# Kernel tuning notes

Hardware: AMD Instinct MI355X
Metric: run time of the kernel (lower is better)

The kernel has to match this reference:

```python
import jax, jax.numpy as jnp
from jax import lax
import numpy as np


D_MODEL = 1024
BATCH = 16
SEQ = 2048
DEPTH = 1

CHUNK = 64
Q_BLOCK = 128
MLA_HEADS = 8
QK_NOPE_DIM = 64
QK_ROPE_DIM = 32
V_HEAD_DIM = 64
Q_LORA_RANK = 256
KV_LORA_RANK = 128
ATTN_WIDTH = MLA_HEADS * V_HEAD_DIM
CONV_WIDTH = D_MODEL - ATTN_WIDTH
CONV_GROUPS = 8
SHORT_CONV_K = 3
D_FF = 2816
FFN_CONV_K = 3
ROPE_THETA = 10000.0
RMS_EPS = 1e-6
LN_EPS = 1e-5
DEEPNORM_ALPHA = (2.0 * DEPTH) ** 0.25
DEEPNORM_BETA = (8.0 * DEPTH) ** -0.25
IN_PROJ_WIDTH = Q_LORA_RANK + KV_LORA_RANK + QK_ROPE_DIM + 3 * CONV_WIDTH


def layer_norm(x, g=None, b=None):
    xf = x.astype(jnp.float32)
    mu = jnp.mean(xf, axis=-1, keepdims=True)
    var = jnp.mean(jnp.square(xf - mu), axis=-1, keepdims=True)
    y = (xf - mu) * lax.rsqrt(var + LN_EPS)
    if g is not None:
        y = y * g.astype(jnp.float32) + b.astype(jnp.float32)
    return y.astype(x.dtype)


def rms_norm(x, g):
    xf = x.astype(jnp.float32)
    y = xf * lax.rsqrt(jnp.mean(jnp.square(xf), axis=-1, keepdims=True) + RMS_EPS)
    return (y * g.astype(jnp.float32)).astype(x.dtype)


def group_rms_norm(y, n_groups, g):
    B, S, W = y.shape
    yf = y.reshape(B, S, n_groups, W // n_groups).astype(jnp.float32)
    yf = yf * lax.rsqrt(jnp.mean(jnp.square(yf), axis=-1, keepdims=True) + RMS_EPS)
    return (yf.reshape(B, S, W) * g.astype(jnp.float32)).astype(y.dtype)


def rope_cos_sin(positions, dim, dtype):
    inv_freq = ROPE_THETA ** (-jnp.arange(0, dim, 2, dtype=jnp.float32) / dim)
    ang = positions.astype(jnp.float32)[..., None] * inv_freq
    return jnp.cos(ang).astype(dtype), jnp.sin(ang).astype(dtype)


def apply_rope(x, cos, sin):
    x1, x2 = jnp.split(x, 2, axis=-1)
    return jnp.concatenate([x1 * cos - x2 * sin, x2 * cos + x1 * sin], axis=-1)


def causal_dwconv(u, w, b):
    K = w.shape[0]
    S = u.shape[1]
    up = jnp.pad(u, ((0, 0), (K - 1, 0), (0, 0)))
    y = b
    for k in range(K):
        y = y + w[k] * up[:, k:k + S]
    return y


def chunk_causal_mla_attention(q_nope, q_rope, k_nope, k_rope, v):
    B, S, H, _ = q_nope.shape
    nb = S // Q_BLOCK
    scale = (QK_NOPE_DIM + QK_ROPE_DIM) ** -0.5
    key_chunk = jnp.arange(S) // CHUNK

    def to_blocks(t):
        return t.reshape((B, nb, Q_BLOCK) + t.shape[2:]).swapaxes(0, 1)

    def block(args):
        qn, qr, bi = args
        s = (jnp.einsum('bqhd,bkhd->bhqk', qn, k_nope)
             + jnp.einsum('bqhr,bkr->bhqk', qr, k_rope)).astype(jnp.float32) * scale
        q_chunk = (bi * Q_BLOCK + jnp.arange(Q_BLOCK)) // CHUNK
        allowed = key_chunk[None, :] <= q_chunk[:, None]
        s = jnp.where(allowed[None, None], s, -1e30)
        p = jax.nn.softmax(s, axis=-1).astype(v.dtype)
        return jnp.einsum('bhqk,bkhd->bqhd', p, v)

    out = lax.map(block, (to_blocks(q_nope), to_blocks(q_rope), jnp.arange(nb)))
    return out.swapaxes(0, 1).reshape(B, S, H * V_HEAD_DIM)


def hybrid_mixer(h, cos, sin, w_in, q_norm_g, w_q_up, kv_norm_g, w_kv_up,
                 conv_w, conv_b, out_norm_g, w_out):
    B, S, _ = h.shape
    proj = h @ w_in
    splits = np.cumsum([Q_LORA_RANK, KV_LORA_RANK, QK_ROPE_DIM, CONV_WIDTH, CONV_WIDTH]).tolist()
    c_q, c_kv, k_rope_raw, gate_b, gate_c, conv_v = jnp.split(proj, splits, axis=-1)

    q = (rms_norm(c_q, q_norm_g) @ w_q_up).reshape(B, S, MLA_HEADS, QK_NOPE_DIM + QK_ROPE_DIM)
    q_nope, q_rope = q[..., :QK_NOPE_DIM], q[..., QK_NOPE_DIM:]
    q_rope = apply_rope(q_rope, cos[:, :, None, :], sin[:, :, None, :])
    kv = (rms_norm(c_kv, kv_norm_g) @ w_kv_up).reshape(B, S, MLA_HEADS, QK_NOPE_DIM + V_HEAD_DIM)
    k_nope, v = kv[..., :QK_NOPE_DIM], kv[..., QK_NOPE_DIM:]
    k_rope = apply_rope(k_rope_raw, cos, sin)
    y_attn = chunk_causal_mla_attention(q_nope, q_rope, k_nope, k_rope, v)

    y_conv = gate_b * causal_dwconv(gate_c * conv_v, conv_w, conv_b)

    y = jnp.concatenate([group_rms_norm(y_attn, MLA_HEADS, out_norm_g[:ATTN_WIDTH]),
                         group_rms_norm(y_conv, CONV_GROUPS, out_norm_g[ATTN_WIDTH:])], axis=-1)
    return y @ w_out


def conv_ffn(h, w_up, ffn_conv_w, ffn_conv_b, w_down):
    u = causal_dwconv(h @ w_up, ffn_conv_w, ffn_conv_b)
    g, val = jnp.split(u, 2, axis=-1)
    return (jax.nn.silu(g) * val) @ w_down


def setup_inputs(seed: int = 0) -> dict:
    key = jax.random.key(seed)
    ks = jax.random.split(key, 24)
    L, D = DEPTH, D_MODEL

    def nrm(k, shape, scale):
        return jax.random.normal(k, shape, jnp.float32) * scale

    def gain(k, shape):
        return 1.0 + 0.02 * jax.random.normal(k, shape, jnp.float32)

    offsets = jax.random.randint(ks[2], (BATCH,), 0, 4096, dtype=jnp.int32)
    positions = offsets[:, None] + jnp.arange(SEQ, dtype=jnp.int32)[None, :]
    return {
        'x': nrm(ks[0], (BATCH, SEQ, D), 1.0),
        'c': nrm(ks[1], (BATCH, D), 1.0),
        'positions': positions,
        'w_ada': nrm(ks[3], (L, D, 6 * D), D ** -0.5),
        'b_ada': nrm(ks[4], (L, 6 * D), 0.02),
        'w_in': nrm(ks[5], (L, D, IN_PROJ_WIDTH), D ** -0.5),
        'q_norm_g': gain(ks[6], (L, Q_LORA_RANK)),
        'w_q_up': nrm(ks[7], (L, Q_LORA_RANK, MLA_HEADS * (QK_NOPE_DIM + QK_ROPE_DIM)), Q_LORA_RANK ** -0.5),
        'kv_norm_g': gain(ks[8], (L, KV_LORA_RANK)),
        'w_kv_up': nrm(ks[9], (L, KV_LORA_RANK, MLA_HEADS * (QK_NOPE_DIM + V_HEAD_DIM)), KV_LORA_RANK ** -0.5),
        'conv_w': nrm(ks[10], (L, SHORT_CONV_K, CONV_WIDTH), SHORT_CONV_K ** -0.5),
        'conv_b': nrm(ks[11], (L, CONV_WIDTH), 0.02),
        'out_norm_g': gain(ks[12], (L, D)),
        'w_out': nrm(ks[13], (L, D, D), D ** -0.5 * DEEPNORM_BETA),
        'ln1_g': gain(ks[14], (L, D)),
        'ln1_b': nrm(ks[15], (L, D), 0.02),
        'w_up': nrm(ks[16], (L, D, 2 * D_FF), D ** -0.5),
        'ffn_conv_w': nrm(ks[17], (L, FFN_CONV_K, 2 * D_FF), FFN_CONV_K ** -0.5),
        'ffn_conv_b': nrm(ks[18], (L, 2 * D_FF), 0.02),
        'w_down': nrm(ks[19], (L, D_FF, D), D_FF ** -0.5 * DEEPNORM_BETA),
        'ln2_g': gain(ks[20], (L, D)),
        'ln2_b': nrm(ks[21], (L, D), 0.02),
    }


def reference(x, c, positions, w_ada, b_ada, w_in, q_norm_g, w_q_up, kv_norm_g, w_kv_up,
              conv_w, conv_b, out_norm_g, w_out, ln1_g, ln1_b, w_up, ffn_conv_w, ffn_conv_b,
              w_down, ln2_g, ln2_b):
    cos, sin = rope_cos_sin(positions, QK_ROPE_DIM, x.dtype)
    c_act = jax.nn.silu(c)
    for l in range(DEPTH):
        mod = c_act @ w_ada[l] + b_ada[l]
        shift_m, scale_m, gate_m, shift_f, scale_f, gate_f = [m[:, None, :] for m in jnp.split(mod, 6, axis=-1)]
        h = layer_norm(x) * (1.0 + scale_m) + shift_m
        mix = hybrid_mixer(h, cos, sin, w_in[l], q_norm_g[l], w_q_up[l], kv_norm_g[l], w_kv_up[l],
                           conv_w[l], conv_b[l], out_norm_g[l], w_out[l])
        x = layer_norm(DEEPNORM_ALPHA * x + gate_m * mix, ln1_g[l], ln1_b[l])
        h = layer_norm(x) * (1.0 + scale_f) + shift_f
        ff = conv_ffn(h, w_up[l], ffn_conv_w[l], ffn_conv_b[l], w_down[l])
        x = layer_norm(DEEPNORM_ALPHA * x + gate_f * ff, ln2_g[l], ln2_b[l])
    return x
```

## Files before the change

kernel.hip:

```cpp
#include <hip/hip_runtime.h>
#include <cstdio>
#include <cstdint>

#define LAS __attribute__((address_space(3)))
#define GAS __attribute__((address_space(1)))
typedef unsigned short bf16_t;
typedef short bf16x8 __attribute__((ext_vector_type(8)));
typedef short s16x4 __attribute__((ext_vector_type(4)));
typedef float f32x4 __attribute__((ext_vector_type(4)));
typedef float f32x2 __attribute__((ext_vector_type(2)));
typedef float f32x16 __attribute__((ext_vector_type(16)));
typedef unsigned u32x4 __attribute__((ext_vector_type(4)));
typedef unsigned u32x2 __attribute__((ext_vector_type(2)));
typedef GAS unsigned gu32;

#ifndef MK_N_LAUNCHES
#define MK_N_LAUNCHES 1
#endif

constexpr int D = 1024, NB = 16, SEQ = 2048, T = NB * SEQ, NH = 8, DFF = 2816, UPW = 2 * DFF;
constexpr int PW = 2048;
constexpr int QW = 768, INW = 1952;
constexpr float ALPHA = 1.189207115002721f;
constexpr float QSCALE = 0.10206207261596575f * 1.4426950408889634f;
// ... 48 lines not shown
struct Unit { int pm, pn; };
struct Gemm { const bf16_t* A; int lda; const bf16_t* Bt; int M, N, K; };

struct StaticOrder {
    int nM, nN, nwg, G, c;
    __device__ void init(int M, int N, int G_, int c_) { nM = M / BM; nN = N / BM; nwg = nM * nN; G = G_; c = c_; }
    __device__ bool next(int i, Unit& u) const {
        const long L = (long)i * G + c; if (L >= nwg) return false;
        int wgid = (int)L; { const int q = nwg / NXCD, r = nwg % NXCD, xcd = wgid % NXCD, off = wgid / NXCD; wgid = (xcd < r ? xcd * (q + 1) : r * (q + 1) + (xcd - r) * q) + off; }
        const int nig = WGM * nN, gid = wgid / nig, fm = gid * WGM, gsz = (nM - fm) < WGM ? (nM - fm) : WGM;
        u.pm = fm + ((wgid % nig) % gsz); u.pn = (wgid % nig) / gsz; return true;
    }
};

template <class Epi, bool ALIGN_EPI>
__device__ __forceinline__ void gemm_phase(LAS unsigned char* lds, const Gemm g, const StaticOrder& S, const Epi& E) {
    int tid = threadIdx.x; asm volatile("" : "+v"(tid));
    const int wid = __builtin_amdgcn_readfirstlane(tid >> 6), lane = tid & 63, wr = wid >> 2, wc = wid & 3, fr = lane & 15, fq = lane >> 4;
    const int K = g.K, nt = K / BK;
    unsigned voffA[2], voffB[2];
#pragma unroll
    for (int i = 0; i < 2; ++i) { int R, C; stage_rc(tid * 16 + i * 8192, R, C);
        voffA[i] = (unsigned)(R * g.lda + C) * 2u; voffB[i] = (unsigned)(R * K + C) * 2u; }
    const size_t kstep = (size_t)(BK * 2);
    const size_t hstepA = (size_t)HALF * g.lda * 2, hstepB = (size_t)HALF * K * 2;
    const size_t tstepA = 2 * hstepA, tstepB = 2 * hstepB;
    const unsigned ldsw = (unsigned)wid * 1024u;
    const int aoff = lds_byte(wr * 64 + fr, fq * 8), boff = lds_byte(wc * 32 + fr, fq * 8);
#define PG8_SA(b, h) (((b) * 2 + (h)) * HTB)
#define PG8_SB(b, h) ((4 + (b) * 2 + (h)) * HTB)
#define PG8_STAGE(bufoff, gbase, voff) do { _Pragma("unroll") for (int _i = 0; _i < 2; ++_i) \
        __builtin_amdgcn_global_load_lds((const unsigned*)((const char*)(gbase) + (voff)[_i]), (LAS unsigned*)(lds + (bufoff) + ldsw + _i * 8192), 16, 0, 0); } while (0)
#define PG8_LDA(dst, b, h) do { _Pragma("unroll") for (int m = 0; m < 4; ++m) _Pragma("unroll") for (int k = 0; k < 2; ++k) dst[m][k] = *(const LAS bf16x8*)(lds + PG8_SA(b, h) + aoff + m * 2048 + k * 1024); } while (0)
#define PG8_LDB(dst, b, h) do { _Pragma("unroll") for (int n = 0; n < 2; ++n) _Pragma("unroll") for (int k = 0; k < 2; ++k) dst[n][k] = *(const LAS bf16x8*)(lds + PG8_SB(b, h) + boff + n * 2048 + k * 1024); } while (0)
#define PG8_MMA(ai, bj, At, Bt) do { __builtin_amdgcn_s_setprio(1); _Pragma("unroll") for (int m = 0; m < 4; ++m) _Pragma("unroll") for (int n = 0; n < 2; ++n) _Pragma("unroll") for (int k = 0; k < 2; ++k) \
        acc[ai][bj][m][n] = __builtin_amdgcn_mfma_f32_16x16x32_bf16(Bt[n][k], At[m][k], acc[ai][bj][m][n], 0, 0, 0); __builtin_amdgcn_s_setprio(0); } while (0)
#define PG8_WAIT_V(n) asm volatile("s_waitcnt vmcnt(" #n ")" ::: "memory")
#define PG8_WAIT_L(n) asm volatile("s_waitcnt lgkmcnt(" #n ")" ::: "memory")
#define PG8_BAR __builtin_amdgcn_s_barrier()
#define PG8_SCHED __builtin_amdgcn_sched_barrier(0)
    Unit cur, nxt; int ui = 0;
    if (!S.next(0, cur)) return;
    f32x4 acc[2][2][4][2];
#pragma unroll
    for (int a = 0; a < 2; ++a)
#pragma unroll
        for (int b = 0; b < 2; ++b)
#pragma unroll
            for (int m = 0; m < 4; ++m)
#pragma unroll
                for (int n = 0; n < 2; ++n) acc[a][b][m][n] = (f32x4){0.f, 0.f, 0.f, 0.f};
    bf16x8 At[4][2], B0[2][2], B1[2][2];
    const char* cA = (const char*)g.A + (size_t)cur.pm * tstepA; const char* cB = (const char*)g.Bt + (size_t)cur.pn * tstepB;
    PG8_STAGE(PG8_SB(0, 0), cB, voffB); PG8_STAGE(PG8_SB(0, 1), cB + hstepB, voffB); PG8_STAGE(PG8_SA(0, 0), cA, voffA); PG8_STAGE(PG8_SA(0, 1), cA + hstepA, voffA);
    if (wr == 1) PG8_BAR;
    PG8_WAIT_V(2); PG8_BAR;
    PG8_STAGE(PG8_SB(1, 0), cB + kstep, voffB); PG8_STAGE(PG8_SA(1, 0), cA + kstep, voffA); PG8_STAGE(PG8_SB(1, 1), cB + hstepB + kstep, voffB);
    PG8_WAIT_V(6); PG8_BAR;
    for (;;) {
        const bool has_next = S.next(ui + 1, nxt);
        const char* nA = has_next ? (const char*)g.A + (size_t)nxt.pm * tstepA : cA; const char* nB = has_next ? (const char*)g.Bt + (size_t)nxt.pn * tstepB : cB;
#pragma nounroll
        for (int t = 0; t < nt; t += 2) {
            const bool last = (t == nt - 2);
            const char* a1 = cA + (size_t)(t + 1) * kstep;
            const char* a2 = last ? nA : cA + (size_t)(t + 2) * kstep; const char* b2 = last ? nB : cB + (size_t)(t + 2) * kstep;
            const char* a3 = a2 + kstep; const char* b3 = b2 + kstep;
            PG8_LDB(B0, 0, 0); PG8_LDB(B1, 0, 1); PG8_SCHED; PG8_LDA(At, 0, 0); PG8_STAGE(PG8_SA(1, 1), a1 + hstepA, voffA);
            PG8_WAIT_V(8); PG8_WAIT_L(0); PG8_BAR; PG8_MMA(0, 0, At, B0); PG8_MMA(0, 1, At, B1); PG8_BAR; PG8_SCHED;
            PG8_LDA(At, 0, 1); PG8_STAGE(PG8_SB(0, 0), b2, voffB); PG8_STAGE(PG8_SB(0, 1), b2 + hstepB, voffB); PG8_STAGE(PG8_SA(0, 0), a2, voffA);
            PG8_WAIT_V(8); PG8_WAIT_L(0); PG8_BAR; PG8_MMA(1, 0, At, B0); PG8_MMA(1, 1, At, B1); PG8_BAR; PG8_SCHED;
            PG8_LDB(B0, 1, 0); PG8_LDB(B1, 1, 1); PG8_SCHED; PG8_LDA(At, 1, 0); PG8_STAGE(PG8_SA(0, 1), a2 + hstepA, voffA);
            PG8_WAIT_V(8); PG8_WAIT_L(0); PG8_BAR; PG8_MMA(0, 0, At, B0); PG8_MMA(0, 1, At, B1); PG8_BAR; PG8_SCHED;
            PG8_LDA(At, 1, 1); PG8_STAGE(PG8_SB(1, 0), b3, voffB); PG8_STAGE(PG8_SB(1, 1), b3 + hstepB, voffB); PG8_STAGE(PG8_SA(1, 0), a3, voffA);
            PG8_WAIT_V(8); PG8_WAIT_L(0); PG8_BAR; PG8_MMA(1, 0, At, B0); PG8_MMA(1, 1, At, B1); PG8_BAR; PG8_SCHED;
        }
        if constexpr (ALIGN_EPI) { if (wr == 0) PG8_BAR; }
        { int t_e = threadIdx.x; asm volatile("" : "+v"(t_e)); const int fr_e = t_e & 15, fq_e = (t_e >> 4) & 3;
          E(acc, cur, wr, wc, fr_e, fq_e); }
        if (!has_next) break;
#pragma unroll
        for (int a = 0; a < 2; ++a)
#pragma unroll
            for (int b = 0; b < 2; ++b)
#pragma unroll
                for (int m = 0; m < 4; ++m)
#pragma unroll
                    for (int n = 0; n < 2; ++n) acc[a][b][m][n] = (f32x4){0.f, 0.f, 0.f, 0.f};
        cur = nxt; cA = nA; cB = nB; ++ui;
        if constexpr (ALIGN_EPI) { if (wr == 1) PG8_BAR; }
    }
    PG8_WAIT_V(0);
    if constexpr (!ALIGN_EPI) { if (wr == 0) PG8_BAR; }
    PG8_BAR;
#undef PG8_SA
#undef PG8_SB
#undef PG8_STAGE
#undef PG8_LDA
#undef PG8_LDB
#undef PG8_MMA
#undef PG8_WAIT_V
#undef PG8_WAIT_L
#undef PG8_BAR
#undef PG8_SCHED
}

typedef f32x4 Acc[2][2][4][2];

struct EpiStore {
    bf16_t* O; int ldc;
    __device__ __forceinline__ void operator()(const Acc& acc, const Unit& u, int wr, int wc, int fr, int fq) const {
        const int row0 = u.pm * BM + wr * 64 + fr, col0 = u.pn * BM + wc * 32 + 8 * fq;
#pragma unroll
        for (int ai = 0; ai < 2; ++ai)
#pragma unroll
            for (int m = 0; m < 4; ++m) { bf16_t* rowp = O + (size_t)(row0 + ai * HALF + m * 16) * ldc + col0;
#pragma unroll
                for (int bj = 0; bj < 2; ++bj) { const f32x4 v0 = acc[ai][bj][m][0], v1 = acc[ai][bj][m][1];
                    u32x4 w; w.x = cvt_pk_bf16(v0[0], v0[1]); w.y = cvt_pk_bf16(v0[2], v0[3]); w.z = cvt_pk_bf16(v1[0], v1[1]); w.w = cvt_pk_bf16(v1[2], v1[3]);
                    *(u32x4*)(rowp + bj * HALF) = w; } }
    }
};

struct EpiP {
    bf16_t* O; float* ssq_q; float* ssq_kv;
    __device__ __forceinline__ void operator()(const Acc& acc, const Unit& u, int wr, int wc, int fr, int fq) const {
        EpiStore st{O, PW}; st(acc, u, wr, wc, fr, fq);
        if (u.pn <= 1) {
            const int row0 = u.pm * BM + wr * 64 + fr; float* dst = (u.pn == 0) ? ssq_q : ssq_kv;
#pragma unroll
            for (int ai = 0; ai < 2; ++ai)
#pragma unroll
                for (int m = 0; m < 4; ++m) { float s = 0.f;
#pragma unroll
                    for (int n = 0; n < 2; ++n) { const f32x4 a = acc[ai][0][m][n]; s += (a[0] * a[0] + a[1] * a[1]) + (a[2] * a[2] + a[3] * a[3]); }
                    if (u.pn == 0) {
#pragma unroll
                        for (int n = 0; n < 2; ++n) { const f32x4 a = acc[ai][1][m][n]; s += (a[0] * a[0] + a[1] * a[1]) + (a[2] * a[2] + a[3] * a[3]); } }
                    s += __shfl_xor(s, 16); s += __shfl_xor(s, 32);
                    if (fq == 0) dst[(size_t)(row0 + ai * HALF + m * 16) * 4 + wc] = s; }
        }
    }
};

struct EpiQ {
    bf16_t* Q; const float* ssq; const float* rope;
    __device__ __forceinline__ void operator()(const Acc& acc, const Unit& u, int wr, int wc, int fr, int fq) const {
        const int row0 = u.pm * BM + wr * 64 + fr;
#pragma unroll
        for (int bj = 0; bj < 2; ++bj) { const int g = 8 * u.pn + 4 * bj + wc; const bool is_rope = (g % 3) == 2;
            bf16_t* qcol = Q + 32 * g;
            if (!is_rope) {
#pragma unroll
                for (int ai = 0; ai < 2; ++ai)
#pragma unroll
                    for (int m = 0; m < 4; ++m) { const int t = row0 + ai * HALF + m * 16;
                        const f32x4 sp = *(const f32x4*)(ssq + (size_t)t * 4);
                        const float f = rsqrtf(((sp[0] + sp[1]) + (sp[2] + sp[3])) * (1.f / 256.f) + 1e-6f) * QSCALE;
                        const f32x4 v0 = acc[ai][bj][m][0] * f, v1 = acc[ai][bj][m][1] * f;
                        u32x4 w; w.x = cvt_pk_bf16(v0[0], v0[1]); w.y = cvt_pk_bf16(v0[2], v0[3]); w.z = cvt_pk_bf16(v1[0], v1[1]); w.w = cvt_pk_bf16(v1[2], v1[3]);
                        *(u32x4*)(qcol + (size_t)t * QW + 8 * fq) = w;
                        if (m & 1) asm volatile("" ::: "memory"); }
            } else {
#pragma unroll
                for (int ai = 0; ai < 2; ++ai)
#pragma unroll
                    for (int m = 0; m < 4; ++m) { const int t = row0 + ai * HALF + m * 16;
                        const f32x4 sp = *(const f32x4*)(ssq + (size_t)t * 4);
                        const float f = rsqrtf(((sp[0] + sp[1]) + (sp[2] + sp[3])) * (1.f / 256.f) + 1e-6f) * QSCALE;
                        const f32x4 cs = *(const f32x4*)(rope + (size_t)t * 32 + 4 * fq), sn = *(const f32x4*)(rope + (size_t)t * 32 + 16 + 4 * fq);
                        const f32x4 a0 = acc[ai][bj][m][0], a1 = acc[ai][bj][m][1];
                        const f32x4 o1 = (a0 * cs - a1 * sn) * f, o2 = (a1 * cs + a0 * sn) * f;
                        u32x2 w1, w2; w1.x = cvt_pk_bf16(o1[0], o1[1]); w1.y = cvt_pk_bf16(o1[2], o1[3]); w2.x = cvt_pk_bf16(o2[0], o2[1]); w2.y = cvt_pk_bf16(o2[2], o2[3]);
                        *(u32x2*)(qcol + (size_t)t * QW + 4 * fq) = w1; *(u32x2*)(qcol + (size_t)t * QW + 16 + 4 * fq) = w2;
                        if (m & 1) asm volatile("" ::: "memory"); }
            } }
    }
};

struct EpiKV {
    bf16_t* KN; bf16_t* V; const float* ssq;
    __device__ __forceinline__ void operator()(const Acc& acc, const Unit& u, int wr, int wc, int fr, int fq) const {
        const int row0 = u.pm * BM + wr * 64 + fr; const int b = u.pm >> 3;
#pragma unroll
        for (int bj = 0; bj < 2; ++bj) { const int g = 8 * u.pn + 4 * bj + wc, head = g >> 2, part = g & 3;
            char* base = (part < 2) ? (char*)KN + (4 * part + fq) * 1024 + fr * 16 : (char*)V + (part - 2) * 4096 + fr * 64 + fq * 16;
            const int mstep = (part < 2) ? 256 : 1024;
            base += (size_t)(b * 8 + head) * 32 * 8192;
#pragma unroll
            for (int ai = 0; ai < 2; ++ai) { const int tile = (4 * u.pm + 2 * ai + wr) & 31;
#pragma unroll
                for (int m = 0; m < 4; ++m) { const int t = row0 + ai * HALF + m * 16;
                    const f32x4 sp = *(const f32x4*)(ssq + (size_t)t * 4);
                    const float f = rsqrtf(((sp[0] + sp[1]) + (sp[2] + sp[3])) * (1.f / 128.f) + 1e-6f);
                    const f32x4 v0 = acc[ai][bj][m][0] * f, v1 = acc[ai][bj][m][1] * f;
                    u32x4 w; w.x = cvt_pk_bf16(v0[0], v0[1]); w.y = cvt_pk_bf16(v0[2], v0[3]); w.z = cvt_pk_bf16(v1[0], v1[1]); w.w = cvt_pk_bf16(v1[2], v1[3]);
                    *(u32x4*)(base + (size_t)tile * 8192 + m * mstep) = w;
                    if (m & 1) asm volatile("" ::: "memory"); } } }
    }
};

__device__ __forceinline__ f32x4 shfl4(f32x4 v, int src) { f32x4 r; r[0] = __shfl(v[0], src); r[1] = __shfl(v[1], src); r[2] = __shfl(v[2], src); r[3] = __shfl(v[3], src); return r; }

struct EpiUp {
    bf16_t* ACT; float* E; const float* cw; const float* cb;
    __device__ __forceinline__ void operator()(const Acc& acc, const Unit& u, int wr, int wc, int fr, int fq) const {
        const int src1 = 16 * fq + ((fr + 15) & 15), src2 = 16 * fq + ((fr + 14) & 15);
        const int cbase = 128 * u.pn + 32 * wc + 8 * fq;
        u32x2 res0[2][4];
#pragma unroll
        for (int n = 0; n < 2; ++n) { const int c0 = cbase + 4 * n;
            const f32x4 wg0 = *(const f32x4*)(cw + c0), wg1 = *(const f32x4*)(cw + UPW + c0), wg2 = *(const f32x4*)(cw + 2 * UPW + c0), bg = *(const f32x4*)(cb + c0);
            const f32x4 wv0 = *(const f32x4*)(cw + DFF + c0), wv1 = *(const f32x4*)(cw + UPW + DFF + c0), wv2 = *(const f32x4*)(cw + 2 * UPW + DFF + c0), bv = *(const f32x4*)(cb + DFF + c0);
#pragma unroll
            for (int ai = 0; ai < 2; ++ai) { f32x4 pg1 = {0.f, 0.f, 0.f, 0.f}, pg2 = pg1, pv1 = pg1, pv2 = pg1;
                const int blk = 4 * u.pm + 2 * ai + wr;
#pragma unroll
                for (int m = 0; m < 4; ++m) { const f32x4 gcur = acc[ai][0][m][n], vcur = acc[ai][1][m][n];
                    const f32x4 rg1 = shfl4(gcur, src1), rg2 = shfl4(gcur, src2), rv1 = shfl4(vcur, src1), rv2 = shfl4(vcur, src2);
                    const f32x4 g1 = (fr >= 1) ? rg1 : pg1, g2 = (fr >= 2) ? rg2 : pg2, v1 = (fr >= 1) ? rv1 : pv1, v2 = (fr >= 2) ? rv2 : pv2;
                    const f32x4 cg = bg + wg0 * g2 + wg1 * g1 + wg2 * gcur, cv = bv + wv0 * v2 + wv1 * v1 + wv2 * vcur;
                    f32x4 a; a[0] = silu_f(cg[0]) * cv[0]; a[1] = silu_f(cg[1]) * cv[1]; a[2] = silu_f(cg[2]) * cv[2]; a[3] = silu_f(cg[3]) * cv[3];
                    u32x2 w; w.x = cvt_pk_bf16(a[0], a[1]); w.y = cvt_pk_bf16(a[2], a[3]);
                    const int t = u.pm * BM + ai * HALF + wr * 64 + m * 16 + fr;
                    if (n == 0) res0[ai][m] = w;
                    else if (!(m == 0 && fr < 2)) { u32x4 o; o.x = res0[ai][m].x; o.y = res0[ai][m].y; o.z = w.x; o.w = w.y; *(u32x4*)(ACT + (size_t)t * DFF + cbase) = o; }
                    if (m == 0 && fr < 2) { float* e = E + ((size_t)blk * 4 + fr) * UPW + c0; *(f32x4*)e = gcur; *(f32x4*)(e + DFF) = vcur; }
                    if (m == 3 && fr >= 14) { float* e = E + ((size_t)blk * 4 + 2 + (fr - 14)) * UPW + c0; *(f32x4*)e = gcur; *(f32x4*)(e + DFF) = vcur; }
                    pg1 = rg1; pg2 = rg2; pv1 = rv1; pv2 = rv2; } } }
    }
};
}

namespace att {
constexpr int K_OFF = 0, KSLOT = 12288, V_OFF = 2 * KSLOT, VSLOT = 8192, WS_OFF = V_OFF + 2 * VSLOT, OST_OFF = WS_OFF + 8 * 256, LDS_END = OST_OFF + 8 * 4096;
static_assert(LDS_END <= RING_BYTES, "attention LDS");
__device__ __forceinline__ int crow(int r, int hi) { return (r & 3) + 8 * (r >> 2) + 4 * hi; }
typedef short v4i16_t __attribute__((ext_vector_type(4)));
__device__ __forceinline__ s16x4 vtr(const LAS unsigned char* p) { return __builtin_bit_cast(s16x4, __builtin_amdgcn_ds_read_tr16_b64_v4i16((LAS v4i16_t*)p)); }
__device__ __forceinline__ void glds(const char* src, LAS unsigned char* dst) { __builtin_amdgcn_global_load_lds((const unsigned*)src, (LAS unsigned*)dst, 16, 0, 0); }
#define ATT_WAIT_BAR() asm volatile("s_waitcnt vmcnt(0) lgkmcnt(0)\n\ts_barrier" ::: "memory")

__device__ __forceinline__ void attn_unit(int b, int h, int qb, const bf16_t* Q, const bf16_t* KN, const bf16_t* KR, const bf16_t* V, bf16_t* Y, const float* ong, LAS unsigned char* lds) {
    int tid = threadIdx.x; asm volatile("" : "+v"(tid));
    const int lane = tid & 63, r32 = lane & 31, hi = lane >> 5; const int wid = __builtin_amdgcn_readfirstlane(tid >> 6);
    const int NT = 4 * qb + 4, jmax = 4 * qb + (wid >> 1);
    const size_t bh = (size_t)(b * 8 + h);
    const char* kn_src = (const char*)KN + bh * 32 * 8192 + wid * 1024 + lane * 16;
    const char* v_src = (const char*)V + bh * 32 * 8192 + wid * 1024 + lane * 16;
    const char* kr_src = (const char*)KR + (size_t)b * 32 * 4096 + (wid & 3) * 1024 + lane * 16;
#define ATT_ISSUE(tile, slot) do { glds(kn_src + (size_t)(tile) * 8192, lds + K_OFF + (slot) * KSLOT + wid * 1024); glds(v_src + (size_t)(tile) * 8192, lds + V_OFF + (slot) * VSLOT + wid * 1024); \
        if (wid < 4) glds(kr_src + (size_t)(tile) * 4096, lds + K_OFF + (slot) * KSLOT + 8192 + wid * 1024); } while (0)
    ATT_ISSUE(0, 0);
    const int t0 = b * SEQ + 256 * qb + 32 * wid;
    bf16x8 qr[6];
    { const bf16_t* qp = Q + (size_t)(t0 + r32) * QW + 96 * h + 8 * hi;
#pragma unroll
      for (int ks = 0; ks < 6; ++ks) qr[ks] = *(const bf16x8*)(qp + 16 * ks); }
    float mrun = -1e30f, lrun = 0.f; f32x16 o[2]; o[0] = f32x16{}; o[1] = f32x16{};
    LAS float* wsf = (LAS float*)(lds + WS_OFF + wid * 256);
    for (int j = 0; j < NT; ++j) {
        ATT_WAIT_BAR();
        const int slot = j & 1;
        if (j + 1 < NT) ATT_ISSUE(j + 1, slot ^ 1);
        if (j <= jmax) {
            const LAS unsigned char* kp = lds + K_OFF + slot * KSLOT + hi * 1024 + r32 * 16;
            f32x16 p0 = f32x16{}, p1 = f32x16{};
#pragma unroll
            for (int ks = 0; ks < 6; ++ks) { const bf16x8 k0 = *(const LAS bf16x8*)(kp + ks * 2048), k1 = *(const LAS bf16x8*)(kp + ks * 2048 + 512);
                p0 = __builtin_amdgcn_mfma_f32_32x32x16_bf16(k0, qr[ks], p0, 0, 0, 0); p1 = __builtin_amdgcn_mfma_f32_32x32x16_bf16(k1, qr[ks], p1, 0, 0, 0); }
            float rm = fmaxf(p0[0], p1[0]);
#pragma unroll
// ... 72 lines not shown
#pragma unroll
        for (unsigned j = 0; j < 16; ++j) { const unsigned c = xb_ld(&bar[XB_XCNT(j)]); sum += c; cnt += (c > 0u) ? 1u : 0u; mine = (j == x) ? c : mine; }
        if (sum == G) break;
        __builtin_amdgcn_s_sleep(1);
        if ((++sp & 255u) == 0u) { if (xb_ld(&bar[XB_TMO])) break; if (sp > XB_SPIN_CAP) { atomicAdd(&bar[XB_TMO], 1u); break; } }
    }
    nloc = mine > 0u ? mine : 1u; nx = cnt > 0u ? cnt : 1u;
}
__device__ __forceinline__ void xcd_barrier(const XcdBarrier& b) {
    asm volatile("s_waitcnt vmcnt(0)" ::: "memory");
    __syncthreads();
    if (threadIdx.x == 0) {
        unsigned* bar = b.bar;
        __builtin_amdgcn_s_waitcnt(0);
        unsigned nloc = b.st[0], nx = b.st[1];
        if (nloc == 0u) { xcd_barrier_complete(bar, b.x, nloc, nx); b.st[0] = nloc; b.st[1] = nx; }
        const unsigned old = xb_add(&bar[XB_XSUB(b.x)], 1u);
        const unsigned gen = old / nloc;
        if (old + 1u == (gen + 1u) * nloc) {
            __builtin_amdgcn_fence(__ATOMIC_RELEASE, "agent");
            asm volatile("s_waitcnt vmcnt(0)" ::: "memory");
            const unsigned og = xb_add(&bar[XB_TOP], 1u);
            const unsigned tg = og / nx;
            if (og + 1u == (tg + 1u) * nx) xb_add(&bar[XB_TOPGEN], 1u);
            else XB_SPIN(xb_ld(&bar[XB_TOPGEN]) == tg, bar);
            __builtin_amdgcn_fence(__ATOMIC_ACQUIRE, "agent");
            xb_add(&bar[XB_XGEN(b.x)], 1u);
            asm volatile("s_waitcnt vmcnt(0)" ::: "memory");
        } else {
            XB_SPIN(xb_ld(&bar[XB_XGEN(b.x)]) == gen, bar);
            __builtin_amdgcn_fence(__ATOMIC_ACQUIRE, "agent");
            asm volatile("s_waitcnt vmcnt(0)" ::: "memory");
        }
    }
    __syncthreads();
}

struct Args { const float* in[22]; const int* pos; float* out; unsigned char* ws; int ph_lo, ph_hi; };
__constant__ float c_invfreq[16] = {1.0f, 0.5623413251903491f, 0.31622776601683794f, 0.1778279410038923f, 0.1f, 0.05623413251903491f, 0.03162277660168379f, 0.01778279410038923f,
                                    0.01f, 0.005623413251903491f, 0.0031622776601683794f, 0.001778279410038923f, 0.001f, 0.0005623413251903491f, 0.00031622776601683794f, 0.0001778279410038923f};

__device__ __forceinline__ int colmap(int which, int s) {
    const int p = (s & ~31) + pg8::perm32(s & 31);
    switch (which) {
        case 0: return p < 416 ? p : (p < 512 ? -1 : p - 96);
        case 1: return ((s >> 5) % 3 == 2) ? s : p;
        case 4: { const int pn = s >> 8, bj = (s >> 7) & 1, wc = (s >> 5) & 3; return bj * DFF + 128 * pn + 32 * wc + pg8::perm32(s & 31); }
        default: return p;
    }
}
__device__ __forceinline__ void p0_transpose_item(const float* W, int ldw, int Ksrc, const float* kscale, bf16_t* WT, int Kdst, int which, LAS float* scr, int item, int nblk, int lane) {
    const int kb = item / nblk, nb = item % nblk, k0 = 64 * kb, s0 = 32 * nb;
    const int cm = colmap(which, s0 + (lane & 31));
#pragma unroll 8
    for (int i = 0; i < 32; ++i) { const int kk = 2 * i + (lane >> 5); const int k = k0 + kk;
        float v = 0.f; if (cm >= 0 && k < Ksrc) { v = W[(size_t)k * ldw + cm]; if (kscale) v *= kscale[k]; }
        scr[kk * 33 + (lane & 31)] = v; }
    asm volatile("s_waitcnt lgkmcnt(0)" ::: "memory");
    const int c = lane & 7;
#pragma unroll
    for (int j = 0; j < 4; ++j) { const int n = (lane >> 3) + 8 * j; const LAS float* s = scr + (8 * c) * 33 + n;
        u32x4 o; o.x = cvt_pk_bf16(s[0 * 33], s[1 * 33]); o.y = cvt_pk_bf16(s[2 * 33], s[3 * 33]); o.z = cvt_pk_bf16(s[4 * 33], s[5 * 33]); o.w = cvt_pk_bf16(s[6 * 33], s[7 * 33]);
        *(u32x4*)(WT + (size_t)(s0 + n) * Kdst + k0 + 8 * c) = o; }
    asm volatile("s_waitcnt lgkmcnt(0)" ::: "memory");
}

constexpr int N_PHASES = 11;
#define OPAQUE_LANE(name) int name##_t = (int)threadIdx.x; asm volatile("" : "+v"(name##_t)); const int name = name##_t & 63

__global__ void __launch_bounds__(512, 2) mk_fwd(Args args) {
    extern __shared__ __attribute__((aligned(16))) unsigned char lds_raw[];
    LAS unsigned char* lds = (LAS unsigned char*)lds_raw;
    volatile LAS unsigned* MISC = (volatile LAS unsigned*)(lds + MISC_OFF);
    const int tid = threadIdx.x, lane = tid & 63, wave = __builtin_amdgcn_readfirstlane(tid >> 6);
    const int G = gridDim.x; const int bx = blockIdx.x; const int vcu = (G % 8 == 0) ? (bx % 8) * (G / 8) + bx / 8 : bx;
    const int gw = vcu * 8 + wave, NGW = G * 8;
    unsigned char* ws = args.ws;
    const float* x = args.in[0]; const float* cvec = args.in[1]; const int* pos = args.pos;
    const float* w_ada = args.in[3]; const float* b_ada = args.in[4]; const float* w_in = args.in[5];
    const float* qg = args.in[6]; const float* w_qup = args.in[7]; const float* kvg = args.in[8]; const float* w_kvup = args.in[9];
    const float* conv_w = args.in[10]; const float* conv_b = args.in[11]; const float* ong = args.in[12]; const float* w_out = args.in[13];
    const float* ln1g = args.in[14]; const float* ln1b = args.in[15]; const float* w_up = args.in[16];
    const float* fcw = args.in[17]; const float* fcb = args.in[18]; const float* w_down = args.in[19];
    const float* ln2g = args.in[20]; const float* ln2b = args.in[21];
    float* out = args.out;
    float* MOD = (float*)(ws + WS_MOD); float* ROPE = (float*)(ws + WS_ROPE); float* SSQQ = (float*)(ws + WS_SSQQ); float* SSQKV = (float*)(ws + WS_SSQKV);
    bf16_t* WIN = (bf16_t*)(ws + WS_WIN); bf16_t* WQ = (bf16_t*)(ws + WS_WQ); bf16_t* WKV = (bf16_t*)(ws + WS_WKV); bf16_t* WOUT = (bf16_t*)(ws + WS_WOUT);
    bf16_t* WUP = (bf16_t*)(ws + WS_WUP); bf16_t* WDN = (bf16_t*)(ws + WS_WDN);
    bf16_t* HB = (bf16_t*)(ws + WS_HB); bf16_t* FF = (bf16_t*)(ws + WS_FF); bf16_t* P = (bf16_t*)(ws + WS_P); bf16_t* MIX = (bf16_t*)(ws + WS_MIX);
    bf16_t* Qb = (bf16_t*)(ws + WS_Q); bf16_t* KN = (bf16_t*)(ws + WS_KN); bf16_t* KR = (bf16_t*)(ws + WS_KR); bf16_t* Vb = (bf16_t*)(ws + WS_V);
    bf16_t* Y = (bf16_t*)(ws + WS_Y); bf16_t* ACT = (bf16_t*)(ws + WS_ACT); float* E = (float*)(ws + WS_E);

    for (int u = tid; u < (LDS_BYTES - LDSCTL_OFF) / 4; u += 512) ((LAS unsigned*)(lds + LDSCTL_OFF))[u] = 0u;
    __syncthreads();
    XcdBarrier bar; bar.bar = (unsigned*)(ws + WS_CTL) + CW_BAR; bar.x = 0; bar.st = nullptr;
    if (MK_N_LAUNCHES == 1) bar = xcd_barrier_post((unsigned*)(ws + WS_CTL) + CW_BAR, MISC + 8);
    const int lo = args.ph_lo, hi = args.ph_hi;
#ifndef PH_MASK
#define PH_MASK 0x7ff
#endif
#define IN(k) (((PH_MASK >> (k)) & 1) && lo <= (k) && (k) < hi)
#define SEAM(k) do { if (IN(k) && IN((k) + 1)) xcd_barrier(bar); } while (0)

    if (IN(0)) {
        OPAQUE_LANE(ln);
        if (bx < 192) {
            LAS float* cact = (LAS float*)lds; LAS float* part = (LAS float*)(lds + 65536);
            for (int i = tid; i < 16 * 1024; i += 512) { const int k = i >> 4, b = i & 15; const float v = cvec[b * D + k]; cact[i] = v / (1.f + __expf(-v)); }
            __syncthreads();
            const int n0 = 32 * bx, col = tid & 31, ks = tid >> 5;
            float a[16];
#pragma unroll
            for (int b = 0; b < 16; ++b) a[b] = 0.f;
            for (int kk = 0; kk < 64; ++kk) { const int k = 64 * ks + kk; const float w = w_ada[(size_t)k * 6144 + n0 + col];
                const LAS f32x4* cp = (const LAS f32x4*)(cact + k * 16);
#pragma unroll
                for (int q4 = 0; q4 < 4; ++q4) { const f32x4 cv = cp[q4]; a[4 * q4 + 0] += w * cv[0]; a[4 * q4 + 1] += w * cv[1]; a[4 * q4 + 2] += w * cv[2]; a[4 * q4 + 3] += w * cv[3]; } }
#pragma unroll
            for (int b = 0; b < 16; ++b) part[(ks * 16 + b) * 32 + col] = a[b];
            __syncthreads();
            { const int b = tid >> 5; float s = 0.f;
              for (int k2 = 0; k2 < 16; ++k2) s += part[(k2 * 16 + b) * 32 + col];
              MOD[b * 6144 + n0 + col] = s + b_ada[n0 + col]; }
            __syncthreads();
        }
        for (int idx = gw * 64 + ln; idx < T * 16; idx += NGW * 64) { const int t = idx >> 4, i = idx & 15; const float ang = (float)pos[t] * c_invfreq[i];
            ROPE[(size_t)t * 32 + i] = cosf(ang); ROPE[(size_t)t * 32 + 16 + i] = sinf(ang); }
        LAS float* scr = (LAS float*)(lds + wave * 16384);
        constexpr int I0 = 16 * 64, I1 = 4 * 24, I2 = 4 * 32, I3 = 16 * 32, I4 = 16 * 176, I5 = 44 * 32, NIT = I0 + I1 + I2 + I3 + I4 + I5;
        for (int it = gw; it < NIT; it += NGW) {
            int r = it;
            if (r < I0) { p0_transpose_item(w_in, INW, D, nullptr, WIN, D, 0, scr, r, 64, ln); continue; } r -= I0;
            if (r < I1) { p0_transpose_item(w_qup, QW, 256, qg, WQ, 256, 1, scr, r, 24, ln); continue; } r -= I1;
            if (r < I2) { p0_transpose_item(w_kvup, 1024, 128, kvg, WKV, 256, 2, scr, r, 32, ln); continue; } r -= I2;
            if (r < I3) { p0_transpose_item(w_out, D, D, nullptr, WOUT, D, 3, scr, r, 32, ln); continue; } r -= I3;
            if (r < I4) { p0_transpose_item(w_up, UPW, D, nullptr, WUP, D, 4, scr, r, 176, ln); continue; } r -= I4;
            p0_transpose_item(w_down, D, DFF, nullptr, WDN, DFF, 5, scr, r, 32, ln);
        }
    }
    SEAM(0);
    if (IN(1)) {
        OPAQUE_LANE(ln);
        for (int row0 = gw * 16; row0 < T; row0 += NGW * 16) { const int b = row0 / SEQ; const float* mb = MOD + b * 6144;
            f32x4 sc[4], sh[4];
#pragma unroll
            for (int j = 0; j < 4; ++j) { const int col = 4 * ln + 256 * j; sh[j] = *(const f32x4*)(mb + col); sc[j] = *(const f32x4*)(mb + 1024 + col) + 1.f; }
            for (int rr = 0; rr < 16; ++rr) { const int t = row0 + rr; const float* xr = x + (size_t)t * D;
                f32x4 v[4]; float s = 0.f;
#pragma unroll
                for (int j = 0; j < 4; ++j) { v[j] = *(const f32x4*)(xr + 4 * ln + 256 * j); s += (v[j][0] + v[j][1]) + (v[j][2] + v[j][3]); }
                const float mean = wave_sum(s) * (1.f / D); float q = 0.f;
#pragma unroll
                for (int j = 0; j < 4; ++j) { v[j] = v[j] - mean; q += (v[j][0] * v[j][0] + v[j][1] * v[j][1]) + (v[j][2] * v[j][2] + v[j][3] * v[j][3]); }
                const float rstd = rsqrtf(wave_sum(q) * (1.f / D) + 1e-5f);
#pragma unroll
                for (int j = 0; j < 4; ++j) { const f32x4 o = v[j] * rstd * sc[j] + sh[j]; u32x2 w; w.x = cvt_pk_bf16(o[0], o[1]); w.y = cvt_pk_bf16(o[2], o[3]);
                    *(u32x2*)(HB + (size_t)t * D + 4 * ln + 256 * j) = w; } } }
    }
    SEAM(1);
    if (IN(2)) {
        pg8::Gemm g{HB, D, WIN, T, PW, D}; pg8::StaticOrder S; S.init(T, PW, G, bx);
        pg8::EpiP E1{P, SSQQ, SSQKV};
        pg8::gemm_phase<pg8::EpiP, true>(lds, g, S, E1);
    }
    SEAM(2);
    if (IN(3)) {
        OPAQUE_LANE(ln);
#ifndef P3_MASK
#define P3_MASK 15
#endif
        if (P3_MASK & 1) { pg8::Gemm g{P, PW, WQ, T, QW, 256}; pg8::StaticOrder S; S.init(T, QW, G, bx); pg8::EpiQ E2{Qb, SSQQ, ROPE}; pg8::gemm_phase<pg8::EpiQ, true>(lds, g, S, E2); }
        if (P3_MASK & 2) { pg8::Gemm g{P + 256, PW, WKV, T, 1024, 256}; pg8::StaticOrder S; S.init(T, 1024, G, bx); pg8::EpiKV E3{KN, Vb, SSQKV}; pg8::gemm_phase<pg8::EpiKV, true>(lds, g, S, E3); }
        if (P3_MASK & 4) for (int row0 = gw * 16; row0 < T; row0 += NGW * 16) {
            const int c0 = 8 * ln;
            float w0[8], w1[8], w2[8], cb8[8], gn[8];
// ... 161 lines not shown
```

Baseline: 1.210 ms.

## Prefetch conv weights to LDS in up-proj epilogue, use DPP shifts, vectorize prologue

The FFN up-projection epilogue now prefetches the depthwise conv weights and bias into a double-buffered LDS region with global_load_lds while the previous tile's epilogue runs, and reads them from LDS instead of global memory. Cross-lane row shifts switch from generic shuffles to DPP row_shr operations. Separately, the phase-0 weight transpose batches its global loads into registers before scaling and storing, and the adaLN modulation GEMV is restructured with vectorized weight loads, a faster silu, and wave-level shuffle reductions. This adds LDS usage and more register pressure in exchange for less global-load latency and shuffle cost in the epilogues.

```diff
diff --git a/kernel.hip b/kernel.hip
--- a/kernel.hip
+++ b/kernel.hip
@@ -124,6 +124,7 @@
                 for (int n = 0; n < 2; ++n) acc[a][b][m][n] = (f32x4){0.f, 0.f, 0.f, 0.f};
     bf16x8 At[4][2], B0[2][2], B1[2][2];
     const char* cA = (const char*)g.A + (size_t)cur.pm * tstepA; const char* cB = (const char*)g.Bt + (size_t)cur.pn * tstepB;
+    if constexpr (Epi::HAS_PREFETCH) E.prefetch(cur, 0, lds, wid, lane);
     PG8_STAGE(PG8_SB(0, 0), cB, voffB); PG8_STAGE(PG8_SB(0, 1), cB + hstepB, voffB); PG8_STAGE(PG8_SA(0, 0), cA, voffA); PG8_STAGE(PG8_SA(0, 1), cA + hstepA, voffA);
     if (wr == 1) PG8_BAR;
     PG8_WAIT_V(2); PG8_BAR;
@@ -149,7 +150,8 @@
         }
         if constexpr (ALIGN_EPI) { if (wr == 0) PG8_BAR; }
         { int t_e = threadIdx.x; asm volatile("" : "+v"(t_e)); const int fr_e = t_e & 15, fq_e = (t_e >> 4) & 3;
-          E(acc, cur, wr, wc, fr_e, fq_e); }
+          if constexpr (Epi::HAS_PREFETCH) { if (has_next) E.prefetch(nxt, (ui + 1) & 1, lds, wid, t_e & 63); E.run(acc, cur, wr, wc, fr_e, fq_e, lds, ui & 1); }
+          else E(acc, cur, wr, wc, fr_e, fq_e); }
         if (!has_next) break;
 #pragma unroll
         for (int a = 0; a < 2; ++a)
@@ -179,7 +181,7 @@
 
 typedef f32x4 Acc[2][2][4][2];
 
-struct EpiStore {
+struct EpiStore { static constexpr bool HAS_PREFETCH = false;
     bf16_t* O; int ldc;
     __device__ __forceinline__ void operator()(const Acc& acc, const Unit& u, int wr, int wc, int fr, int fq) const {
         const int row0 = u.pm * BM + wr * 64 + fr, col0 = u.pn * BM + wc * 32 + 8 * fq;
@@ -194,7 +196,7 @@
     }
 };
 
-struct EpiP {
+struct EpiP { static constexpr bool HAS_PREFETCH = false;
     bf16_t* O; float* ssq_q; float* ssq_kv;
     __device__ __forceinline__ void operator()(const Acc& acc, const Unit& u, int wr, int wc, int fr, int fq) const {
         EpiStore st{O, PW}; st(acc, u, wr, wc, fr, fq);
@@ -215,7 +217,7 @@
     }
 };
 
-struct EpiQ {
+struct EpiQ { static constexpr bool HAS_PREFETCH = false;
     bf16_t* Q; const float* ssq; const float* rope;
     __device__ __forceinline__ void operator()(const Acc& acc, const Unit& u, int wr, int wc, int fr, int fq) const {
         const int row0 = u.pm * BM + wr * 64 + fr;
@@ -250,7 +252,7 @@
     }
 };
 
-struct EpiKV {
+struct EpiKV { static constexpr bool HAS_PREFETCH = false;
     bf16_t* KN; bf16_t* V; const float* ssq;
     __device__ __forceinline__ void operator()(const Acc& acc, const Unit& u, int wr, int wc, int fr, int fq) const {
         const int row0 = u.pm * BM + wr * 64 + fr; const int b = u.pm >> 3;
@@ -272,24 +274,32 @@
     }
 };
 
-__device__ __forceinline__ f32x4 shfl4(f32x4 v, int src) { f32x4 r; r[0] = __shfl(v[0], src); r[1] = __shfl(v[1], src); r[2] = __shfl(v[2], src); r[3] = __shfl(v[3], src); return r; }
-
-struct EpiUp {
+template <int CTRL> __device__ __forceinline__ float dppf(float v) { return __builtin_bit_cast(float, __builtin_amdgcn_update_dpp(0, __builtin_bit_cast(int, v), CTRL, 0xf, 0xf, true)); }
+template <int CTRL> __device__ __forceinline__ f32x4 dpp4(f32x4 v) { f32x4 r; r[0] = dppf<CTRL>(v[0]); r[1] = dppf<CTRL>(v[1]); r[2] = dppf<CTRL>(v[2]); r[3] = dppf<CTRL>(v[3]); return r; }
+
+constexpr int CW_LDS = RING_BYTES + 1024;
+struct EpiUp { static constexpr bool HAS_PREFETCH = true;
     bf16_t* ACT; float* E; const float* cw; const float* cb;
-    __device__ __forceinline__ void operator()(const Acc& acc, const Unit& u, int wr, int wc, int fr, int fq) const {
-        const int src1 = 16 * fq + ((fr + 15) & 15), src2 = 16 * fq + ((fr + 14) & 15);
-        const int cbase = 128 * u.pn + 32 * wc + 8 * fq;
+    __device__ __forceinline__ void prefetch(const Unit& u, int buf, LAS unsigned char* lds, int wid, int lane) const {
+        if (wid < 4) { const float* base = (wid < 3) ? cw + (size_t)wid * UPW : cb;
+            const float* src = base + 128 * u.pn + ((lane & 32) ? DFF : 0) + 4 * (lane & 31);
+            __builtin_amdgcn_global_load_lds((const unsigned*)src, (LAS unsigned*)(lds + CW_LDS + buf * 4096 + wid * 1024), 16, 0, 0); }
+    }
+    __device__ __forceinline__ void run(const Acc& acc, const Unit& u, int wr, int wc, int fr, int fq, LAS unsigned char* lds, int buf) const {
+        const int cl = 32 * wc + 8 * fq;
+        const int cbase = 128 * u.pn + cl;
+        const LAS float* wl = (const LAS float*)(lds + CW_LDS + buf * 4096) + cl;
         u32x2 res0[2][4];
 #pragma unroll
         for (int n = 0; n < 2; ++n) { const int c0 = cbase + 4 * n;
-            const f32x4 wg0 = *(const f32x4*)(cw + c0), wg1 = *(const f32x4*)(cw + UPW + c0), wg2 = *(const f32x4*)(cw + 2 * UPW + c0), bg = *(const f32x4*)(cb + c0);
-            const f32x4 wv0 = *(const f32x4*)(cw + DFF + c0), wv1 = *(const f32x4*)(cw + UPW + DFF + c0), wv2 = *(const f32x4*)(cw + 2 * UPW + DFF + c0), bv = *(const f32x4*)(cb + DFF + c0);
+            const f32x4 wg0 = *(const LAS f32x4*)(wl + 4 * n), wg1 = *(const LAS f32x4*)(wl + 256 + 4 * n), wg2 = *(const LAS f32x4*)(wl + 512 + 4 * n), bg = *(const LAS f32x4*)(wl + 768 + 4 * n);
+            const f32x4 wv0 = *(const LAS f32x4*)(wl + 128 + 4 * n), wv1 = *(const LAS f32x4*)(wl + 384 + 4 * n), wv2 = *(const LAS f32x4*)(wl + 640 + 4 * n), bv = *(const LAS f32x4*)(wl + 896 + 4 * n);
 #pragma unroll
             for (int ai = 0; ai < 2; ++ai) { f32x4 pg1 = {0.f, 0.f, 0.f, 0.f}, pg2 = pg1, pv1 = pg1, pv2 = pg1;
                 const int blk = 4 * u.pm + 2 * ai + wr;
 #pragma unroll
                 for (int m = 0; m < 4; ++m) { const f32x4 gcur = acc[ai][0][m][n], vcur = acc[ai][1][m][n];
-                    const f32x4 rg1 = shfl4(gcur, src1), rg2 = shfl4(gcur, src2), rv1 = shfl4(vcur, src1), rv2 = shfl4(vcur, src2);
+                    const f32x4 rg1 = dpp4<0x121>(gcur), rg2 = dpp4<0x122>(gcur), rv1 = dpp4<0x121>(vcur), rv2 = dpp4<0x122>(vcur);
                     const f32x4 g1 = (fr >= 1) ? rg1 : pg1, g2 = (fr >= 2) ? rg2 : pg2, v1 = (fr >= 1) ? rv1 : pv1, v2 = (fr >= 2) ? rv2 : pv2;
                     const f32x4 cg = bg + wg0 * g2 + wg1 * g1 + wg2 * gcur, cv = bv + wv0 * v2 + wv1 * v1 + wv2 * vcur;
                     f32x4 a; a[0] = silu_f(cg[0]) * cv[0]; a[1] = silu_f(cg[1]) * cv[1]; a[2] = silu_f(cg[2]) * cv[2]; a[3] = silu_f(cg[3]) * cv[3];
@@ -468,10 +478,14 @@
 __device__ __forceinline__ void p0_transpose_item(const float* W, int ldw, int Ksrc, const float* kscale, bf16_t* WT, int Kdst, int which, LAS float* scr, int item, int nblk, int lane) {
     const int kb = item / nblk, nb = item % nblk, k0 = 64 * kb, s0 = 32 * nb;
     const int cm = colmap(which, s0 + (lane & 31));
-#pragma unroll 8
-    for (int i = 0; i < 32; ++i) { const int kk = 2 * i + (lane >> 5); const int k = k0 + kk;
-        float v = 0.f; if (cm >= 0 && k < Ksrc) { v = W[(size_t)k * ldw + cm]; if (kscale) v *= kscale[k]; }
-        scr[kk * 33 + (lane & 31)] = v; }
+    float tv[32];
+#pragma unroll
+    for (int i = 0; i < 32; ++i) { const int k = k0 + 2 * i + (lane >> 5); tv[i] = (cm >= 0 && k < Ksrc) ? W[(size_t)k * ldw + cm] : 0.f; }
+    if (kscale) {
+#pragma unroll
+        for (int i = 0; i < 32; ++i) { const int k = k0 + 2 * i + (lane >> 5); if (k < Ksrc) tv[i] *= kscale[k]; } }
+#pragma unroll
+    for (int i = 0; i < 32; ++i) scr[(2 * i + (lane >> 5)) * 33 + (lane & 31)] = tv[i];
     asm volatile("s_waitcnt lgkmcnt(0)" ::: "memory");
     const int c = lane & 7;
 #pragma unroll
@@ -522,21 +536,31 @@
         OPAQUE_LANE(ln);
         if (bx < 192) {
             LAS float* cact = (LAS float*)lds; LAS float* part = (LAS float*)(lds + 65536);
-            for (int i = tid; i < 16 * 1024; i += 512) { const int k = i >> 4, b = i & 15; const float v = cvec[b * D + k]; cact[i] = v / (1.f + __expf(-v)); }
+            const int n0 = 32 * bx, c4 = tid & 7, kr = tid >> 3;
+            f32x4 wv[16];
+#pragma unroll
+            for (int i = 0; i < 16; ++i) wv[i] = *(const f32x4*)(w_ada + (size_t)(kr + 64 * i) * 6144 + n0 + 4 * c4);
+            for (int i = tid; i < 16 * 1024; i += 512) { const float v = cvec[i]; cact[i] = v * frcp(1.f + fexp2(-LOG2E * v)); }
             __syncthreads();
-            const int n0 = 32 * bx, col = tid & 31, ks = tid >> 5;
-            float a[16];
-#pragma unroll
-            for (int b = 0; b < 16; ++b) a[b] = 0.f;
-            for (int kk = 0; kk < 64; ++kk) { const int k = 64 * ks + kk; const float w = w_ada[(size_t)k * 6144 + n0 + col];
-                const LAS f32x4* cp = (const LAS f32x4*)(cact + k * 16);
-#pragma unroll
-                for (int q4 = 0; q4 < 4; ++q4) { const f32x4 cv = cp[q4]; a[4 * q4 + 0] += w * cv[0]; a[4 * q4 + 1] += w * cv[1]; a[4 * q4 + 2] += w * cv[2]; a[4 * q4 + 3] += w * cv[3]; } }
-#pragma unroll
-            for (int b = 0; b < 16; ++b) part[(ks * 16 + b) * 32 + col] = a[b];
+            f32x4 a[16];
+#pragma unroll
+            for (int b = 0; b < 16; ++b) a[b] = (f32x4){0.f, 0.f, 0.f, 0.f};
+#pragma unroll
+            for (int i = 0; i < 16; ++i) { const int k = kr + 64 * i;
+#pragma unroll
+                for (int b = 0; b < 16; ++b) a[b] += wv[i] * cact[b * 1024 + k];
+                if ((i & 1) == 1) asm volatile("" ::: "memory"); }
+#pragma unroll
+            for (int b = 0; b < 16; ++b)
+#pragma unroll
+                for (int e = 0; e < 4; ++e) { float v = a[b][e]; v += __shfl_xor(v, 8); v += __shfl_xor(v, 16); v += __shfl_xor(v, 32); a[b][e] = v; }
+            if (ln < 8) {
+#pragma unroll
+                for (int b = 0; b < 16; ++b) *(LAS f32x4*)(part + (wave * 16 + b) * 32 + 4 * c4) = a[b]; }
             __syncthreads();
-            { const int b = tid >> 5; float s = 0.f;
-              for (int k2 = 0; k2 < 16; ++k2) s += part[(k2 * 16 + b) * 32 + col];
+            { const int b = tid >> 5, col = tid & 31; float s = 0.f;
+#pragma unroll
+              for (int w8 = 0; w8 < 8; ++w8) s += part[(w8 * 16 + b) * 32 + col];
               MOD[b * 6144 + n0 + col] = s + b_ada[n0 + col]; }
             __syncthreads();
         }
```

Result: faster. 1.151 ms (-4.8%).
